# Kernel tuning notes

Measured on AMD Instinct MI355X. Metric: run time of the kernel, lower is better.

The kernel has to match this reference:

```python
"""One layer of a bidirectional hybrid encoder trunk (Hymba-style parallel head groups).

Layer (pre-RMSNorm, plain residual adds):
  x = x + 1/2 * SwiGLU_1(RMSNorm(x))                      macaron half-step FFN
  h = RMSNorm(x); P = h @ w_in                             single combined input projection
      P[:, :, :1536]  -> Hyena group   (v, x1, x2; 512 channels = 8 channel groups of 64)
      P[:, :, 1536:]  -> attention group (q, k, v; 8 heads x 64)
  y_hy = x2 * (H2 * (x1 * (H1 * v)))                       order-2 Hyena, bidirectional long convs
  y_at = mixture of dilated sliding-window attentions with ALiBi, merged by softmax denominators
  x = x + concat(RMSNorm(y_hy), RMSNorm(y_at)) @ w_out     single output projection
  x = x + 1/2 * SwiGLU_2(RMSNorm(x))                      macaron half-step FFN
  out = RMSNorm(x)
Input x: (BATCH, SEQ, D_MODEL) float32. Output: (BATCH, SEQ, D_MODEL).
"""
import math
import jax, jax.numpy as jnp
from jax import lax
import numpy as np

D_MODEL = 1024
BATCH = 8
SEQ = 2048
DEPTH = 1

D_MIX = D_MODEL
D_HYENA = D_MIX // 2
D_ATTN = D_MIX - D_HYENA
HEAD_DIM = 64
N_HEADS = D_ATTN // HEAD_DIM
HYENA_ORDER = 2
SHORT_CONV = 3
FILTER_EMB = 33
FILTER_BANDS = (FILTER_EMB - 1) // 2
FILTER_WIDTH = 64
N_DIRS = 2
DECAY_TARGET = 1e-2
FAST_DECAY_PCT = 0.3
SLOW_DECAY_PCT = 1.5
DILATED_PATTERNS = ((128, 1), (512, 4), (2048, 16))
D_FF = 2816
RMS_EPS = 1e-6
NEG_INF = -1e30


def rmsnorm(x, g):
    xf = x.astype(jnp.float32)
    y = xf * lax.rsqrt(jnp.mean(xf * xf, axis=-1, keepdims=True) + RMS_EPS)
    return (y * g.astype(jnp.float32)).astype(x.dtype)


def swiglu(h, w_gate, w_up, w_down):
    return (jax.nn.silu(h @ w_gate) * (h @ w_up)) @ w_down


def alibi_slopes():
    return jnp.asarray(np.array([2.0 ** (-8.0 * (i + 1) / N_HEADS) for i in range(N_HEADS)], np.float32))


def short_conv(u, w, b):
    L = u.shape[1]
    r = SHORT_CONV // 2
    up = jnp.pad(u, ((0, 0), (r, r), (0, 0)))
    y = b
    for i in range(SHORT_CONV):
        y = y + up[:, i:i + L] * w[i]
    return y


def hyena_filters(L, fw1, fb1, fw2, fb2, fw3, fb3, fw_out, f_freq):
    t = jnp.linspace(0.0, 1.0, L, dtype=jnp.float32)[:, None]
    w = 2.0 * math.pi * jnp.arange(L, dtype=jnp.float32)[:, None] / L
    f = jnp.linspace(1e-4, FILTER_BANDS - 1, FILTER_BANDS, dtype=jnp.float32)[None, :]
    z = jnp.concatenate([t, jnp.cos(f * w), -jnp.sin(f * w)], axis=-1)
    freq = f_freq.astype(jnp.float32)
    h = jnp.sin(freq * (z @ fw1.astype(jnp.float32) + fb1.astype(jnp.float32)))
    h = jnp.sin(freq * (h @ fw2.astype(jnp.float32) + fb2.astype(jnp.float32)))
    h = jnp.sin(freq * (h @ fw3.astype(jnp.float32) + fb3.astype(jnp.float32)))
    k = (h @ fw_out.astype(jnp.float32)).reshape(L, HYENA_ORDER, N_DIRS, D_HYENA)
    max_decay = math.log(DECAY_TARGET) / FAST_DECAY_PCT
    min_decay = math.log(DECAY_TARGET) / SLOW_DECAY_PCT
    deltas = jnp.linspace(min_decay, max_decay, D_HYENA, dtype=jnp.float32)
    decay = jnp.exp(-t * jnp.abs(deltas)[None, :])
    return k * decay[:, None, None, :]


def bidir_long_conv(u, h_fwd, h_bwd, skip):
    L = u.shape[1]
    h_full = jnp.concatenate([h_fwd, jnp.zeros_like(h_fwd[:1]), h_bwd[:0:-1]], axis=0)
    Hf = jnp.fft.rfft(h_full, axis=0)
    U = jnp.fft.rfft(u, n=2 * L, axis=1)
    y = jnp.fft.irfft(U * Hf[None], n=2 * L, axis=1)[:, :L]
    return y + u * skip


def hyena_mixer(u3, conv_w, conv_b, fw1, fb1, fw2, fb2, fw3, fb3, fw_out, f_freq, f_skip):
    L = u3.shape[1]
    u = short_conv(u3.astype(jnp.float32), conv_w.astype(jnp.float32), conv_b.astype(jnp.float32))
    v, x1, x2 = jnp.split(u, 3, axis=-1)
    filt = hyena_filters(L, fw1, fb1, fw2, fb2, fw3, fb3, fw_out, f_freq)
    skip = f_skip.astype(jnp.float32)
    z = v
    for o, gate in enumerate((x1, x2)):
        z = gate * bidir_long_conv(z, filt[:, o, 0], filt[:, o, 1], skip[o])
    return z


def dilated_window_attention(q, k, v, window, dilation, slopes):
    B, S, H, Dh = q.shape
    R = window // (2 * dilation)
    Lsub = S // dilation
    nblk = -(-Lsub // R)
    Lp = nblk * R

    def to_sub(a):
        return a.reshape(B, Lsub, dilation, H, Dh).transpose(0, 2, 3, 1, 4)

    qs, ks, vs = to_sub(q), to_sub(k), to_sub(v)
    qs = jnp.pad(qs, ((0, 0), (0, 0), (0, 0), (0, Lp - Lsub), (0, 0)))
    pad_kv = ((0, 0), (0, 0), (0, 0), (R, Lp - Lsub + R), (0, 0))
    ks, vs = jnp.pad(ks, pad_kv), jnp.pad(vs, pad_kv)
    qb = qs.reshape(B, dilation, H, nblk, R, Dh)

    def band(a):
        ab = a.reshape(B, dilation, H, nblk + 2, R, Dh)
        return jnp.concatenate([ab[:, :, :, :nblk], ab[:, :, :, 1:nblk + 1], ab[:, :, :, 2:]], axis=4)

    kb, vb = band(ks), band(vs)
    scores = jnp.einsum('bdhnqc,bdhnkc->bdhnqk', qb, kb) / math.sqrt(Dh)
    qi = jnp.arange(nblk)[:, None, None] * R + jnp.arange(R)[None, :, None]
    kj = jnp.arange(nblk)[:, None, None] * R + jnp.arange(3 * R)[None, None, :] - R
    rel = kj - qi
    valid = (jnp.abs(rel) <= R) & (kj >= 0) & (kj < Lsub)
    alibi = -slopes[:, None, None, None] * (dilation * jnp.abs(rel)).astype(jnp.float32)[None]
    scores = jnp.where(valid, scores + alibi[None, None], NEG_INF)
    m = jnp.max(scores, axis=-1, keepdims=True)
    p = jnp.exp(scores - m)
    den = jnp.sum(p, axis=-1, keepdims=True)
    out = jnp.einsum('bdhnqk,bdhnkc->bdhnqc', p, vb) / den
    lse = (m + jnp.log(den))[..., 0]
    out = out.reshape(B, dilation, H, Lp, Dh)[:, :, :, :Lsub].transpose(0, 3, 1, 2, 4).reshape(B, S, H, Dh)
    lse = lse.reshape(B, dilation, H, Lp)[..., :Lsub].transpose(0, 3, 1, 2).reshape(B, S, H)
    return out, lse


def dilated_attention_mixer(a3):
    B, S, _ = a3.shape
    a3 = a3.astype(jnp.float32)
    q, k, v = [t.reshape(B, S, N_HEADS, HEAD_DIM) for t in jnp.split(a3, 3, axis=-1)]
    slopes = alibi_slopes()
    outs, lses = [], []
    for window, dilation in DILATED_PATTERNS:
        o, l = dilated_window_attention(q, k, v, window, dilation, slopes)
        outs.append(o)
        lses.append(l)
    wts = jax.nn.softmax(jnp.stack(lses, axis=0), axis=0)
    out = jnp.sum(wts[..., None] * jnp.stack(outs, axis=0), axis=0)
    return out.reshape(B, S, D_ATTN)


def setup_inputs(seed: int = 0) -> dict:
    key = jax.random.key(seed)
    ks = jax.random.split(key, 32)
    f32 = jnp.float32
    nrm = lambda k, shape, s: jax.random.normal(k, shape, f32) * s
    gain = lambda k, n: 1.0 + 0.02 * jax.random.normal(k, (n,), f32)
    D, F = D_MODEL, D_FF
    return {
        "x": jax.random.normal(ks[0], (BATCH, SEQ, D), f32),
        "ffn1_norm_g": gain(ks[1], D),
        "ffn1_w_gate": nrm(ks[2], (D, F), D ** -0.5),
        "ffn1_w_up": nrm(ks[3], (D, F), D ** -0.5),
        "ffn1_w_down": nrm(ks[4], (F, D), F ** -0.5),
        "mix_norm_g": gain(ks[5], D),
        "w_in": nrm(ks[6], (D, 3 * D_HYENA + 3 * D_ATTN), D ** -0.5),
        "hy_conv_w": nrm(ks[7], (SHORT_CONV, 3 * D_HYENA), SHORT_CONV ** -0.5),
        "hy_conv_b": nrm(ks[8], (3 * D_HYENA,), 0.02),
        "hy_filt_w1": nrm(ks[9], (FILTER_EMB, FILTER_WIDTH), FILTER_EMB ** -0.5),
        "hy_filt_b1": nrm(ks[10], (FILTER_WIDTH,), 0.1),
        "hy_filt_w2": nrm(ks[11], (FILTER_WIDTH, FILTER_WIDTH), FILTER_WIDTH ** -0.5),
        "hy_filt_b2": nrm(ks[12], (FILTER_WIDTH,), 0.1),
        "hy_filt_w3": nrm(ks[13], (FILTER_WIDTH, FILTER_WIDTH), FILTER_WIDTH ** -0.5),
        "hy_filt_b3": nrm(ks[14], (FILTER_WIDTH,), 0.1),
        "hy_filt_w_out": nrm(ks[15], (FILTER_WIDTH, HYENA_ORDER * N_DIRS * D_HYENA), 0.1 * FILTER_WIDTH ** -0.5),
        "hy_filt_freq": 1.0 + 0.1 * jax.random.normal(ks[16], (FILTER_WIDTH,), f32),
        "hy_filt_skip": nrm(ks[17], (HYENA_ORDER, D_HYENA), 0.5),
        "hy_out_norm_g": gain(ks[18], D_HYENA),
        "attn_out_norm_g": gain(ks[19], D_ATTN),
        "w_out": nrm(ks[20], (D_MIX, D), D_MIX ** -0.5),
        "ffn2_norm_g": gain(ks[21], D),
        "ffn2_w_gate": nrm(ks[22], (D, F), D ** -0.5),
        "ffn2_w_up": nrm(ks[23], (D, F), D ** -0.5),
        "ffn2_w_down": nrm(ks[24], (F, D), F ** -0.5),
        "final_norm_g": gain(ks[25], D),
    }


def reference(x, ffn1_norm_g, ffn1_w_gate, ffn1_w_up, ffn1_w_down, mix_norm_g, w_in,
              hy_conv_w, hy_conv_b, hy_filt_w1, hy_filt_b1, hy_filt_w2, hy_filt_b2,
              hy_filt_w3, hy_filt_b3, hy_filt_w_out, hy_filt_freq, hy_filt_skip,
              hy_out_norm_g, attn_out_norm_g, w_out, ffn2_norm_g, ffn2_w_gate, ffn2_w_up,
              ffn2_w_down, final_norm_g):
    for _ in range(DEPTH):
        x = x + 0.5 * swiglu(rmsnorm(x, ffn1_norm_g), ffn1_w_gate, ffn1_w_up, ffn1_w_down)
        h = rmsnorm(x, mix_norm_g)
        proj = h @ w_in
        y_hy = hyena_mixer(proj[..., :3 * D_HYENA], hy_conv_w, hy_conv_b,
                           hy_filt_w1, hy_filt_b1, hy_filt_w2, hy_filt_b2,
                           hy_filt_w3, hy_filt_b3, hy_filt_w_out, hy_filt_freq, hy_filt_skip)
        y_at = dilated_attention_mixer(proj[..., 3 * D_HYENA:])
        y = jnp.concatenate([rmsnorm(y_hy, hy_out_norm_g), rmsnorm(y_at, attn_out_norm_g)], axis=-1)
        x = x + (y.astype(x.dtype) @ w_out)
        x = x + 0.5 * swiglu(rmsnorm(x, ffn2_norm_g), ffn2_w_gate, ffn2_w_up, ffn2_w_down)
    return rmsnorm(x, final_norm_g)
```

## Files before the change

### kernel.hip

```cpp
#include <hip/hip_runtime.h>
#include <hip/hip_cooperative_groups.h>
#include <cstdio>
#include <cstdint>
namespace cg = cooperative_groups;
namespace pg8 {
#define PG8_LAS __attribute__((address_space(3)))
typedef unsigned short bf16_t;
typedef short bf16x8 __attribute__((ext_vector_type(8)));
typedef float f32x4 __attribute__((ext_vector_type(4)));
typedef unsigned u32x4 __attribute__((ext_vector_type(4)));
constexpr int BM = 256, BK = 64, HALF = 128, HTB = HALF * BK * 2  , STAGE_BYTES = 8 * HTB, NXCD = 8, WGM = 8;

__host__ __device__ __forceinline__ int lds_byte(int r, int c) { const int st = (r >> 4) * 2 + (c >> 5), rr = r & 15, cc = c & 31, ob = rr * 64 + cc * 2; return st * 1024 + (ob ^ (((ob >> 9) & 1) << 5)); }
__host__ __device__ __forceinline__ void stage_rc(int b, int& R, int& C) { const int st = b / 1024, sb = b % 1024, swz = sb ^ (((sb >> 9) & 1) << 5); R = (st >> 1) * 16 + swz / 64; C = (st & 1) * 32 + (swz % 64) / 2; }
__host__ __device__ __forceinline__ int perm32(int rho) { const int n = rho >> 4, i = rho & 15; return 8 * (i >> 2) + 4 * n + (i & 3); }

struct Unit { int pm, pn, z; };
struct Gemm { const bf16_t* A; const bf16_t* Bt; int M, N, K; const bf16_t* A2; const bf16_t* Bt2; };

struct StaticOrder {
    int nM, nN, nwg, G, c;
    __host__ __device__ void init(int M, int N, int G_, int c_) { nM = M / BM; nN = N / BM; nwg = nM * nN; G = G_; c = c_; }
    __host__ __device__ bool next(int i, Unit& u) const {
        const long L = (long)i * G + c; if (L >= nwg) return false;
// ... 212 lines not shown
    if constexpr (Epi::AFTER_DRAIN) { E.fused(acc, cur, wr, wc, fr, fq, lds, wid, lane); S.done(cur); }
#undef PG8_SA
#undef PG8_SB
#undef PG8_STAGE
#undef PG8_LDA
#undef PG8_LDB
#undef PG8_MMA
#undef PG8_WAIT_V
#undef PG8_WAIT_L
#undef PG8_BAR
#undef PG8_SCHED
}
}
constexpr int NWAVES = 8;
constexpr int M = 16384, D = 1024, FF = 2816, NBATCH = 8, SEQ = 2048, DH = 512, NQKV = 1536;
constexpr float RMS_EPS = 1e-6f;
constexpr int LDS_BYTES = 147456;
constexpr size_t MiB = 1u << 20;
constexpr size_t WS_W1A = 0, WS_W1D = 11 * MiB, WS_WIN = 17 * MiB, WS_WOUT = 23 * MiB, WS_W2A = 25 * MiB, WS_W2D = 36 * MiB;
constexpr size_t WS_XN = 42 * MiB;
constexpr size_t WS_H = 74 * MiB;
constexpr size_t WS_PT = 74 * MiB;
constexpr size_t WS_QKV = 122 * MiB;
constexpr size_t WS_YHT = 170 * MiB;
constexpr size_t WS_YA = 186 * MiB;
constexpr size_t WS_Y = 202 * MiB;
constexpr size_t WS_G = 234 * MiB;
constexpr size_t WS_SS = 242 * MiB;
constexpr size_t WS_BAR = 243 * MiB;
constexpr size_t WS_END = 244 * MiB;

#define LAS __attribute__((address_space(3)))
typedef unsigned short bf16;
typedef float f32x4 __attribute__((ext_vector_type(4)));
typedef unsigned u32x4 __attribute__((ext_vector_type(4)));
using pg8::u32x2;
typedef short bf16x8 __attribute__((ext_vector_type(8)));
typedef short s16x4 __attribute__((ext_vector_type(4)));
#define LDS_WAIT() asm volatile("s_waitcnt lgkmcnt(0)" ::: "memory")
using pg8::cvt_pk_bf16;
__device__ __forceinline__ float bf2f(unsigned v) { return __uint_as_float(v << 16); }
__device__ __forceinline__ unsigned f2bf(float f) { return cvt_pk_bf16(f, 0.f) & 0xffffu; }
__device__ __forceinline__ float wave_sum(float v) {
#pragma unroll
    for (int o = 1; o < 64; o <<= 1) v += __shfl_xor(v, o);
    return v;
}

struct Params { const float* in[26]; float* out; unsigned char* ws; };
enum { I_X = 0, I_G1, I_WG1, I_WU1, I_WD1, I_GMIX, I_WIN, I_CW, I_CB, I_FW1, I_FB1, I_FW2, I_FB2, I_FW3, I_FB3, I_FWO, I_FREQ, I_SKIP, I_GHY, I_GAT, I_WOUT, I_G2, I_WG2, I_WU2, I_WD2, I_GFIN };

__device__ __forceinline__ void p0_transpose_item(const float* W, int K, int N, bf16* WT, int k0, int n0, int drow0, LAS float* scr, int lane) {
    float tv[32];
    const float* wp = W + (size_t)(k0 + (lane >> 5)) * N + n0 + (lane & 31);
#pragma unroll
    for (int i = 0; i < 32; ++i) tv[i] = wp[(size_t)(2 * i) * N];
#pragma unroll
    for (int i = 0; i < 32; ++i) scr[(2 * i + (lane >> 5)) * 33 + (lane & 31)] = tv[i];
    LDS_WAIT();
    const int c = lane & 7;
#pragma unroll
    for (int j = 0; j < 4; ++j) { const int n = (lane >> 3) + 8 * j; const LAS float* s = scr + (8 * c) * 33 + n;
        u32x4 o; o.x = cvt_pk_bf16(s[0 * 33], s[1 * 33]); o.y = cvt_pk_bf16(s[2 * 33], s[3 * 33]); o.z = cvt_pk_bf16(s[4 * 33], s[5 * 33]); o.w = cvt_pk_bf16(s[6 * 33], s[7 * 33]);
        *(u32x4*)(WT + (size_t)(drow0 + n) * K + k0 + 8 * c) = o; }
    LDS_WAIT();
}
__device__ __forceinline__ void p0_transpose_mat(const float* W, int K, int N, bf16* WT, int mode, int item, LAS float* scr, int lane) {
    const int nblk = N / 32, kb = item / nblk, nb = item % nblk, n0 = 32 * nb;
    const int drow0 = mode == 0 ? n0 : (256 * (n0 / 128) + (n0 % 128) + (mode == 2 ? 128 : 0));
    p0_transpose_item(W, K, N, WT, 64 * kb, n0, drow0, scr, lane);
}
__device__ __forceinline__ void rms_row_to_bf16(const float* xrow, const float* g, bf16* orow, int lane) {
    const f32x4* xr = (const f32x4*)xrow + lane; const f32x4* gr = (const f32x4*)g + lane;
    f32x4 v[4]; float s = 0.f;
#pragma unroll
    for (int j = 0; j < 4; ++j) { v[j] = xr[64 * j]; s += (v[j].x * v[j].x + v[j].y * v[j].y) + (v[j].z * v[j].z + v[j].w * v[j].w); }
    const float rstd = 1.0f / sqrtf(wave_sum(s) * (1.f / D) + RMS_EPS);
    u32x2* o8 = (u32x2*)orow + lane;
#pragma unroll
    for (int j = 0; j < 4; ++j) { const f32x4 gv = gr[64 * j]; u32x2 w; w.x = cvt_pk_bf16(v[j].x * rstd * gv.x, v[j].y * rstd * gv.y); w.y = cvt_pk_bf16(v[j].z * rstd * gv.z, v[j].w * rstd * gv.w); o8[64 * j] = w; }
}
__device__ __forceinline__ void rms_row_to_f32_ss(const float* xrow, const float* g, float* orow, float ss, int lane) {
    const f32x4* xr = (const f32x4*)xrow + lane; const f32x4* gr = (const f32x4*)g + lane;
    const float rstd = 1.0f / sqrtf(ss * (1.f / D) + RMS_EPS);
    f32x4* o = (f32x4*)orow + lane;
#pragma unroll
    for (int j = 0; j < 4; ++j) { const f32x4 gv = gr[64 * j]; o[64 * j] = xr[64 * j] * rstd * gv; }
}
__device__ __forceinline__ void rms_row_to_f32(const float* xrow, const float* g, float* orow, int lane) {
    const f32x4* xr = (const f32x4*)xrow + lane; const f32x4* gr = (const f32x4*)g + lane;
    f32x4 v[4]; float s = 0.f;
#pragma unroll
    for (int j = 0; j < 4; ++j) { v[j] = xr[64 * j]; s += (v[j].x * v[j].x + v[j].y * v[j].y) + (v[j].z * v[j].z + v[j].w * v[j].w); }
    const float rstd = 1.0f / sqrtf(wave_sum(s) * (1.f / D) + RMS_EPS);
    f32x4* o = (f32x4*)orow + lane;
#pragma unroll
    for (int j = 0; j < 4; ++j) { const f32x4 gv = gr[64 * j]; o[64 * j] = v[j] * rstd * gv; }
}

__device__ __forceinline__ void filt_gen(const Params& p, LAS unsigned char* lds, int tid) {
    const int wave = tid >> 6, j = tid & 63;
    LAS float* zb = (LAS float*)lds + wave * 192; LAS float* ha = zb + 64; LAS float* hb = zb + 128;
    LAS float* w1l = (LAS float*)(lds + 8192); LAS float* w2l = w1l + 33 * 64; LAS float* w3l = w2l + 64 * 64; LAS float* h3l = w3l + 64 * 64;
    bf16* G = (bf16*)(p.ws + WS_G);
    for (int i = tid; i < 33 * 64; i += NWAVES * 64) w1l[i] = p.in[I_FW1][i];
    for (int i = tid; i < 64 * 64; i += NWAVES * 64) { w2l[i] = p.in[I_FW2][i]; w3l[i] = p.in[I_FW3][i]; }
    const float fq = p.in[I_FREQ][j], b1 = p.in[I_FB1][j], b2 = p.in[I_FB2][j], b3 = p.in[I_FB3][j];
    __syncthreads();
    for (int base = blockIdx.x * 8; base < SEQ; base += gridDim.x * 8) {
        const int pos = base + wave;
        const float tl = (float)pos / 2047.0f, w = (6.283185307179586f * (float)pos) / 2048.0f;
        if (j < 33) { float z; if (j == 0) z = tl; else { const int i = (j - 1) & 15; const float f = 1e-4f + (float)i * ((15.0f - 1e-4f) / 15.0f); z = (j <= 16) ? cosf(f * w) : -sinf(f * w); } zb[j] = z; }
        __syncthreads();
        { float a = b1;
#pragma unroll
          for (int i = 0; i < 33; ++i) a += zb[i] * w1l[i * 64 + j];
          ha[j] = sinf(fq * a); }
        __syncthreads();
        { float a = b2;
#pragma unroll
          for (int i = 0; i < 64; ++i) a += ha[i] * w2l[i * 64 + j];
          hb[j] = sinf(fq * a); }
        __syncthreads();
        { float a = b3;
#pragma unroll
          for (int i = 0; i < 64; ++i) a += hb[i] * w3l[i * 64 + j];
          h3l[wave * 64 + j] = sinf(fq * a); }
        __syncthreads();
        float acc[4][8];
#pragma unroll
        for (int q = 0; q < 4; ++q)
#pragma unroll
            for (int pp = 0; pp < 8; ++pp) acc[q][pp] = 0.f;
        const float* wo = p.in[I_FWO] + tid;
#pragma unroll 2
        for (int j4 = 0; j4 < 16; ++j4) {
            f32x4 hv[8];
#pragma unroll
            for (int pp = 0; pp < 8; ++pp) hv[pp] = *(const LAS f32x4*)(h3l + pp * 64 + 4 * j4);
#pragma unroll
            for (int q = 0; q < 4; ++q) { const float* wq = wo + (size_t)(4 * j4) * 2048 + 512 * q;
                const float w0 = wq[0], w1 = wq[2048], w2 = wq[4096], w3 = wq[6144];
#pragma unroll
                for (int pp = 0; pp < 8; ++pp) acc[q][pp] += (hv[pp].x * w0 + hv[pp].y * w1) + (hv[pp].z * w2 + hv[pp].w * w3); }
        }
#pragma unroll
        for (int q = 0; q < 4; ++q) { const int col = tid + 512 * q, o = col >> 10, dir = (col >> 9) & 1, c = col & 511;
            const float ad = 3.0701134573253943f + (float)c * ((15.350567286626972f - 3.0701134573253943f) / 511.0f);
            bf16* gp = G + (size_t)(c * 2 + o) * 4096;
            float v[8];
#pragma unroll
            for (int pp = 0; pp < 8; ++pp) v[pp] = acc[q][pp] * expf(-((float)(base + pp) / 2047.0f) * ad);
            if (dir == 0) { u32x4 w4; w4.x = cvt_pk_bf16(v[0], v[1]); w4.y = cvt_pk_bf16(v[2], v[3]); w4.z = cvt_pk_bf16(v[4], v[5]); w4.w = cvt_pk_bf16(v[6], v[7]); *(u32x4*)(gp + 2048 + base) = w4; }
            else {
#pragma unroll
                for (int pp = 0; pp < 8; ++pp) { if (base + pp > 0) gp[2048 - base - pp] = (bf16)f2bf(v[pp]); else gp[0] = 0; } }
        }
        __syncthreads();
    }
}

__device__ __forceinline__ float sconv(const bf16* row, int t, float w0, float w1, float w2, float bias) {
    float a = bias + w1 * bf2f(row[t]);
    if (t > 0) a += w0 * bf2f(row[t - 1]);
    if (t < SEQ - 1) a += w2 * bf2f(row[t + 1]);
    return a;
}
__device__ __forceinline__ void conv_unit_scalar(const Params& p, LAS unsigned char* lds, int c, int tid) {
    LAS float* g = (LAS float*)lds;
    LAS bf16* zA = (LAS bf16*)(lds + 16384);
    LAS bf16* zB = (LAS bf16*)(lds + 16384 + 32768);
    const bf16* PT = (const bf16*)(p.ws + WS_PT); const bf16* G = (const bf16*)(p.ws + WS_G); bf16* YHT = (bf16*)(p.ws + WS_YHT);
    const float* cw = p.in[I_CW]; const float* cb = p.in[I_CB];
    float x1c[4][8], x2c[4][8];
    {
        const float v0 = cw[c], v1 = cw[1536 + c], v2 = cw[3072 + c], vb = cb[c];
        const float a0 = cw[512 + c], a1 = cw[1536 + 512 + c], a2 = cw[3072 + 512 + c], ab = cb[512 + c];
        const float b0 = cw[1024 + c], b1 = cw[1536 + 1024 + c], b2 = cw[3072 + 1024 + c], bb = cb[1024 + c];
#pragma unroll
        for (int k = 0; k < 4; ++k)
#pragma unroll
            for (int b = 0; b < 8; ++b) { const int t = tid + 512 * k;
                zA[b * 2048 + t] = (bf16)f2bf(sconv(PT + (size_t)c * M + b * SEQ, t, v0, v1, v2, vb));
                x1c[k][b] = sconv(PT + (size_t)(512 + c) * M + b * SEQ, t, a0, a1, a2, ab);
                x2c[k][b] = sconv(PT + (size_t)(1024 + c) * M + b * SEQ, t, b0, b1, b2, bb); }
    }
    for (int o = 0; o < 2; ++o) {
        __syncthreads();
#pragma unroll
        for (int e = 0; e < 8; ++e) { const int idx = tid + 512 * e; g[idx] = bf2f(G[(size_t)(c * 2 + o) * 4096 + idx]); }
        __syncthreads();
        const LAS bf16* zin = o ? zB : zA;
        float acc[4][8];
#pragma unroll
        for (int k = 0; k < 4; ++k)
#pragma unroll
            for (int b = 0; b < 8; ++b) acc[k][b] = 0.f;
        for (int s = 0; s < SEQ; ++s) {
            float zv[8];
#pragma unroll
            for (int b = 0; b < 8; ++b) zv[b] = bf2f(zin[b * 2048 + s]);
#pragma unroll
            for (int k = 0; k < 4; ++k) { const float gv = g[2048 + tid + 512 * k - s];
#pragma unroll
                for (int b = 0; b < 8; ++b) acc[k][b] += gv * zv[b]; }
        }
        const float skip = p.in[I_SKIP][o * 512 + c];
#pragma unroll
        for (int k = 0; k < 4; ++k)
#pragma unroll
            for (int b = 0; b < 8; ++b) { const int t = tid + 512 * k; const float y = acc[k][b] + bf2f(zin[b * 2048 + t]) * skip;
                if (o == 0) zB[b * 2048 + t] = (bf16)f2bf(x1c[k][b] * y); else YHT[(size_t)c * M + b * SEQ + t] = (bf16)f2bf(x2c[k][b] * y); }
    }
    __syncthreads();
}
#define XB_TMO      128
#define XB_XCNT(j)  (256  + 64 * (j))
#define XB_XSUB(j)  (1280 + 64 * (j))
#define XB_XGEN(j)  (2304 + 64 * (j))
#define XB_TOP      3328
#define XB_TOPGEN   3392
#define XCD_BAR_WORDS 3456
#define XB_SPIN_CAP (1u << 18)

__device__ __forceinline__ unsigned xb_ld(unsigned* p)              { return __hip_atomic_load(p, __ATOMIC_RELAXED, __HIP_MEMORY_SCOPE_AGENT); }
__device__ __forceinline__ unsigned xb_add(unsigned* p, unsigned v) { return __hip_atomic_fetch_add(p, v, __ATOMIC_RELAXED, __HIP_MEMORY_SCOPE_AGENT); }
__device__ __forceinline__ unsigned xb_xcc_id() { return (unsigned)__builtin_amdgcn_s_getreg((3 << 11) | 20) & 0xFu; }
#define XB_SPIN(cond, bar) do { unsigned _sp = 0; while (cond) { __builtin_amdgcn_s_sleep(1); \
    if ((++_sp & 255u) == 0u) { if (xb_ld(&(bar)[XB_TMO])) break; if (_sp > XB_SPIN_CAP) { atomicAdd(&(bar)[XB_TMO], 1u); break; } } } } while (0)

struct XcdBarrier {
    unsigned* bar; unsigned x;
    volatile LAS unsigned* st;
};

__device__ __forceinline__ XcdBarrier xcd_barrier_post(unsigned* bar, volatile LAS unsigned* st) {
    XcdBarrier b; b.bar = bar; b.x = xb_xcc_id(); b.st = st;
    if (threadIdx.x == 0) (void)xb_add(&bar[XB_XCNT(b.x)], 1u);
    return b;
}
__device__ __forceinline__ void xcd_barrier_complete(unsigned* bar, unsigned x, unsigned& nloc, unsigned& nx) {
    const unsigned G = gridDim.x * gridDim.y * gridDim.z;
    unsigned sum, cnt, mine, sp = 0u;
    for (;;) {
        sum = 0u; cnt = 0u; mine = 0u;
#pragma unroll
        for (unsigned j = 0; j < 16; ++j) { const unsigned c = xb_ld(&bar[XB_XCNT(j)]); sum += c; cnt += (c > 0u) ? 1u : 0u; mine = (j == x) ? c : mine; }
        if (sum == G) break;
        __builtin_amdgcn_s_sleep(1);
        if ((++sp & 255u) == 0u) { if (xb_ld(&bar[XB_TMO])) break; if (sp > XB_SPIN_CAP) { atomicAdd(&bar[XB_TMO], 1u); break; } }
    }
    nloc = mine > 0u ? mine : 1u; nx = cnt > 0u ? cnt : 1u;
}

__device__ __forceinline__ void xcd_barrier(const XcdBarrier& b) {
    asm volatile("s_waitcnt vmcnt(0)" ::: "memory");
    __syncthreads();
    if (threadIdx.x == 0) {
        unsigned* bar = b.bar;
        __builtin_amdgcn_s_waitcnt(0);
        unsigned nloc = b.st[0], nx = b.st[1];
        if (nloc == 0u) { xcd_barrier_complete(bar, b.x, nloc, nx); b.st[0] = nloc; b.st[1] = nx; }
        const unsigned old = xb_add(&bar[XB_XSUB(b.x)], 1u);
        const unsigned gen = old / nloc;
        if (old + 1u == (gen + 1u) * nloc) {
            __builtin_amdgcn_fence(__ATOMIC_RELEASE, "agent");
            asm volatile("s_waitcnt vmcnt(0)" ::: "memory");
            const unsigned og = xb_add(&bar[XB_TOP], 1u);
            const unsigned tg = og / nx;
            if (og + 1u == (tg + 1u) * nx) xb_add(&bar[XB_TOPGEN], 1u);
            else XB_SPIN(xb_ld(&bar[XB_TOPGEN]) == tg, bar);
            __builtin_amdgcn_fence(__ATOMIC_ACQUIRE, "agent");
            xb_add(&bar[XB_XGEN(b.x)], 1u);
            asm volatile("s_waitcnt vmcnt(0)" ::: "memory");
        } else {
            XB_SPIN(xb_ld(&bar[XB_XGEN(b.x)]) == gen, bar);
            __builtin_amdgcn_fence(__ATOMIC_ACQUIRE, "agent");
            asm volatile("s_waitcnt vmcnt(0)" ::: "memory");
        }
    }
    __syncthreads();
}
constexpr int CV_GCS = 8224, CV_ZBLK = 79, CV_ZA = 8 * CV_GCS, CV_ZB = CV_ZA + CV_ZBLK * 512;
static_assert(CV_ZB + CV_ZBLK * 512 <= LDS_BYTES - 64, "conv LDS map");
__device__ __forceinline__ void conv_build_gc(LAS unsigned char* lds, int tid, const u32x4 lo, const u32x4 hi) {
    const unsigned d[8] = {lo.x, lo.y, lo.z, lo.w, hi.x, hi.y, hi.z, hi.w};
#pragma unroll
    for (int s = 0; s < 8; ++s) {
        unsigned w[4];
#pragma unroll
        for (int j = 0; j < 4; ++j) { const int x = 8 + s - 2 * j, m = x >> 1;
            if (x & 1) w[j] = __builtin_amdgcn_alignbit(d[m], d[m], 16);
            else w[j] = (d[m] & 0xffffu) | (d[m - 1] & 0xffff0000u); }
        *(LAS u32x4*)(lds + s * CV_GCS + tid * 16) = (u32x4){w[0], w[1], w[2], w[3]};
    }
}
__device__ __forceinline__ void conv_mma(LAS unsigned char* lds, int zoff, int wave, int lane, f32x4 (&acc)[4][2]) {
    const int fr = lane & 15, fq = lane >> 4;
    const int Dlo = 8 * wave - 63, Dhi = 8 * wave + 7;
    const LAS unsigned char* ap = lds + (fr & 7) * CV_GCS + (8 * fq - 8 * (fr >> 3) + 2048) * 2 - 64 * Dlo;
    const LAS unsigned char* zp = lds + zoff + ((fr >> 3) + 7 + 8 * wave - Dlo) * 512 + (fr & 7) * 64 + fq * 16;
#pragma unroll
    for (int jt = 0; jt < 4; ++jt) { acc[jt][0] = (f32x4){0.f, 0.f, 0.f, 0.f}; acc[jt][1] = (f32x4){0.f, 0.f, 0.f, 0.f}; }
    bf16x8 a0 = *(const LAS bf16x8*)ap, a1 = *(const LAS bf16x8*)(ap - 32), bv[4];
#pragma unroll
    for (int jt = 0; jt < 4; ++jt) bv[jt] = *(const LAS bf16x8*)(zp + 1024 * jt);
#pragma unroll 2
    for (int i = 0; i <= Dhi - Dlo; ++i) {
        const int in = i < Dhi - Dlo ? i + 1 : i;
        const bf16x8 na0 = *(const LAS bf16x8*)(ap - 64 * in), na1 = *(const LAS bf16x8*)(ap - 64 * in - 32);
        bf16x8 nb[4];
#pragma unroll
        for (int jt = 0; jt < 4; ++jt) nb[jt] = *(const LAS bf16x8*)(zp + 1024 * jt - 512 * in);
#pragma unroll
        for (int jt = 0; jt < 4; ++jt) {
            acc[jt][0] = __builtin_amdgcn_mfma_f32_16x16x32_bf16(a0, bv[jt], acc[jt][0], 0, 0, 0);
            acc[jt][1] = __builtin_amdgcn_mfma_f32_16x16x32_bf16(a1, bv[jt], acc[jt][1], 0, 0, 0); }
        a0 = na0; a1 = na1;
#pragma unroll
        for (int jt = 0; jt < 4; ++jt) bv[jt] = nb[jt];
    }
}
__device__ __forceinline__ f32x4 sconv4(const bf16* row, int t0, float w0, float w1, float w2, float bias) {
    const u32x2 v = *(const u32x2*)(row + t0);
    const float c0 = bf2f(v.x & 0xffffu), c1 = bf2f(v.x >> 16), c2 = bf2f(v.y & 0xffffu), c3 = bf2f(v.y >> 16);
    const float pm = t0 > 0 ? bf2f(row[t0 - 1]) : 0.f, pp = t0 + 4 < SEQ ? bf2f(row[t0 + 4]) : 0.f;
    f32x4 o; o.x = bias + w0 * pm + w1 * c0 + w2 * c1; o.y = bias + w0 * c0 + w1 * c1 + w2 * c2; o.z = bias + w0 * c1 + w1 * c2 + w2 * c3; o.w = bias + w0 * c2 + w1 * c3 + w2 * pp;
    return o;
}
__device__ __forceinline__ void conv_unit_mfma(const Params& p, LAS unsigned char* lds, int c, int tid) {
    const int lane = tid & 63, wave = __builtin_amdgcn_readfirstlane(tid >> 6), fr = lane & 15, fq = lane >> 4, nb = fr >> 3, b = fr & 7;
    const bf16* PT = (const bf16*)(p.ws + WS_PT); const bf16* G = (const bf16*)(p.ws + WS_G); bf16* YHT = (bf16*)(p.ws + WS_YHT);
    const float* cw = p.in[I_CW]; const float* cb = p.in[I_CB];
    u32x4 glo[2], ghi[2];
#pragma unroll
    for (int o = 0; o < 2; ++o) { const bf16* gp = G + (size_t)(c * 2 + o) * 4096 + 4088 - 8 * tid; glo[o] = *(const u32x4*)gp;
        if (tid > 0) ghi[o] = *(const u32x4*)(gp + 8); else { unsigned zz; asm volatile("v_mov_b32 %0, 0" : "=v"(zz)); ghi[o] = (u32x4){zz, zz, zz, zz}; } }
    __syncthreads();
    { unsigned zz; asm volatile("v_mov_b32 %0, 0" : "=v"(zz));
#pragma unroll
        for (int k = 0; k < 2; ++k) { const int q = tid + 512 * k; if (q < 960) { const int z = q >= 480, r = q - 480 * z;
            *(LAS u32x4*)(lds + (z ? CV_ZB : CV_ZA) + (r < 224 ? r * 16 : 71 * 512 + (r - 224) * 16)) = (u32x4){zz, zz, zz, zz}; } } }
    f32x4 x1c[4][2], x2c[4][2];
    {
        const float v0 = cw[c], v1 = cw[1536 + c], v2 = cw[3072 + c], vb = cb[c];
        const float a0 = cw[512 + c], a1 = cw[1536 + 512 + c], a2 = cw[3072 + 512 + c], ab = cb[512 + c];
        const float b0 = cw[1024 + c], b1 = cw[1536 + 1024 + c], b2 = cw[3072 + 1024 + c], bb = cb[1024 + c];
#pragma unroll
        for (int jt = 0; jt < 4; ++jt)
#pragma unroll
            for (int h = 0; h < 2; ++h) { const int P = 8 * wave + 2 * jt + nb, t0 = 32 * P + 16 * h + 4 * fq;
                const f32x4 v = sconv4(PT + (size_t)c * M + b * SEQ, t0, v0, v1, v2, vb);
                u32x2 w; w.x = cvt_pk_bf16(v.x, v.y); w.y = cvt_pk_bf16(v.z, v.w);
                *(LAS u32x2*)(lds + CV_ZA + (P + 7) * 512 + b * 64 + (16 * h + 4 * fq) * 2) = w;
                x1c[jt][h] = sconv4(PT + (size_t)(512 + c) * M + b * SEQ, t0, a0, a1, a2, ab);
                x2c[jt][h] = sconv4(PT + (size_t)(1024 + c) * M + b * SEQ, t0, b0, b1, b2, bb); }
    }
#pragma unroll
    for (int o = 0; o < 2; ++o) {
        if (o == 1) __syncthreads();
        conv_build_gc(lds, tid, glo[o], ghi[o]);
        __syncthreads();
        f32x4 acc[4][2];
        const int zoff = o ? CV_ZB : CV_ZA;
        conv_mma(lds, zoff, wave, lane, acc);
        const float skip = p.in[I_SKIP][o * 512 + c];
#pragma unroll
        for (int jt = 0; jt < 4; ++jt)
#pragma unroll
            for (int h = 0; h < 2; ++h) { const int P = 8 * wave + 2 * jt + nb, t0 = 32 * P + 16 * h + 4 * fq;
                const u32x2 zi = *(const LAS u32x2*)(lds + zoff + (P + 7) * 512 + b * 64 + (16 * h + 4 * fq) * 2);
                f32x4 y; y.x = acc[jt][h].x + bf2f(zi.x & 0xffffu) * skip; y.y = acc[jt][h].y + bf2f(zi.x >> 16) * skip; y.z = acc[jt][h].z + bf2f(zi.y & 0xffffu) * skip; y.w = acc[jt][h].w + bf2f(zi.y >> 16) * skip;
                const f32x4 gate = o ? x2c[jt][h] : x1c[jt][h]; y = y * gate;
                u32x2 w; w.x = cvt_pk_bf16(y.x, y.y); w.y = cvt_pk_bf16(y.z, y.w);
                if (o == 0) *(LAS u32x2*)(lds + CV_ZB + (P + 7) * 512 + b * 64 + (16 * h + 4 * fq) * 2) = w;
                else *(u32x2*)(YHT + (size_t)c * M + b * SEQ + t0) = w; }
    }
}
typedef short v4i16_t __attribute__((ext_vector_type(4)));
__device__ __forceinline__ s16x4 vtr(const LAS unsigned char* p) { return __builtin_bit_cast(s16x4, __builtin_amdgcn_ds_read_tr16_b64_v4i16((LAS v4i16_t*)p)); }
constexpr int ATT_VROW = 144;
constexpr int ATT_WAVE_LDS = 32 * ATT_VROW;
constexpr int ATT_NPAIR = 23;
__device__ __forceinline__ void att_pair_params(int pi, int tq0, int& st, int& kb) {
    if (pi < 5) { st = 16; kb = tq0 - 1024 + 512 * pi; }
    else if (pi < 11) { st = 4; kb = tq0 - 256 + 128 * (pi - 5); }
    else { st = 1; kb = tq0 - 64 + 32 * (pi - 11); }
}
__device__ __forceinline__ void att_load(const bf16* QKVb, int h, int st, int kb, int lane, bf16x8 (&kf)[2][2], u32x4 (&vv)[4]) {
    const int fr = lane & 15, fq = lane >> 4;
#pragma unroll
    for (int ab = 0; ab < 2; ++ab) { int tk = kb + st * (16 * ab + fr); tk = tk < 0 ? 0 : (tk > SEQ - 1 ? SEQ - 1 : tk);
        const bf16* kp = QKVb + (size_t)tk * NQKV + 512 + h * 64 + 8 * fq;
        kf[ab][0] = *(const bf16x8*)kp; kf[ab][1] = *(const bf16x8*)(kp + 32); }
#pragma unroll
    for (int e = 0; e < 4; ++e) { int tk = kb + st * (8 * e + (lane >> 3)); tk = tk < 0 ? 0 : (tk > SEQ - 1 ? SEQ - 1 : tk);
        vv[e] = *(const u32x4*)(QKVb + (size_t)tk * NQKV + 1024 + h * 64 + (lane & 7) * 8); }
}
struct AttState { float m, lpart; f32x4 oacc[4]; };
__device__ __forceinline__ void att_compute(AttState& S, LAS unsigned char* vl, int st, int kb, int tq, int lane, float slope2, const bf16x8 (&qf)[2], const bf16x8 (&kf)[2][2], const u32x4 (&vv)[4]) {
    const int fr = lane & 15, fq = lane >> 4;
    const float LOG2E = 1.4426950408889634f, NEG = -1e30f, sc2 = 0.125f * LOG2E;
    f32x4 s[2];
#pragma unroll
    for (int ab = 0; ab < 2; ++ab) { s[ab] = (f32x4){0.f, 0.f, 0.f, 0.f};
        s[ab] = __builtin_amdgcn_mfma_f32_16x16x32_bf16(kf[ab][0], qf[0], s[ab], 0, 0, 0);
        s[ab] = __builtin_amdgcn_mfma_f32_16x16x32_bf16(kf[ab][1], qf[1], s[ab], 0, 0, 0); }
#pragma unroll
    for (int e = 0; e < 4; ++e) *(LAS u32x4*)(vl + (8 * e + (lane >> 3)) * ATT_VROW + (lane & 7) * 16) = vv[e];
    float sv[8]; float mx = NEG;
#pragma unroll
    for (int ab = 0; ab < 2; ++ab)
#pragma unroll
        for (int r = 0; r < 4; ++r) { const int tk = kb + st * (16 * ab + 4 * fq + r); const int dl = tk - tq, adl = dl < 0 ? -dl : dl;
            const bool valid = ((unsigned)tk < (unsigned)SEQ) && (adl <= 64 * st);
            const float x = s[ab][r] * sc2 - slope2 * (float)adl; sv[ab * 4 + r] = valid ? x : NEG; mx = fmaxf(mx, sv[ab * 4 + r]); }
    mx = fmaxf(mx, __shfl_xor(mx, 16)); mx = fmaxf(mx, __shfl_xor(mx, 32));
    const float mnew = fmaxf(S.m, mx), alpha = __builtin_amdgcn_exp2f(S.m - mnew); S.m = mnew;
    float pv[8], ps = 0.f;
#pragma unroll
    for (int i = 0; i < 8; ++i) { pv[i] = sv[i] > -1e29f ? __builtin_amdgcn_exp2f(sv[i] - mnew) : 0.f; ps += pv[i]; }
    S.lpart = S.lpart * alpha + ps;
#pragma unroll
    for (int mt = 0; mt < 4; ++mt) S.oacc[mt] = S.oacc[mt] * alpha;
    u32x4 pw; pw.x = cvt_pk_bf16(pv[0], pv[1]); pw.y = cvt_pk_bf16(pv[2], pv[3]); pw.z = cvt_pk_bf16(pv[4], pv[5]); pw.w = cvt_pk_bf16(pv[6], pv[7]);
    const bf16x8 pb = __builtin_bit_cast(bf16x8, pw);
    LDS_WAIT();
    const LAS unsigned char* va = vl + (4 * fq + (fr >> 2)) * ATT_VROW + (fr & 3) * 8;
#pragma unroll
    for (int mt = 0; mt < 4; ++mt) { const s16x4 lo = vtr(va + mt * 32), hi = vtr(va + 16 * ATT_VROW + mt * 32);
        const bf16x8 vf = (bf16x8){lo[0], lo[1], lo[2], lo[3], hi[0], hi[1], hi[2], hi[3]};
        S.oacc[mt] = __builtin_amdgcn_mfma_f32_16x16x32_bf16(vf, pb, S.oacc[mt], 0, 0, 0); }
    LDS_WAIT();
}
__device__ __forceinline__ void attn_item(const Params& p, LAS unsigned char* vl, int item, int lane) {
    const int rcls = item & 15, stile = (item >> 4) & 7, h = (item >> 7) & 7, b = item >> 10;
    const int fr = lane & 15, fq = lane >> 4;
    const bf16* QKVb = (const bf16*)(p.ws + WS_QKV) + (size_t)b * SEQ * NQKV;
    const int tq0 = 256 * stile + rcls, tq = tq0 + 16 * fr;
    bf16x8 qf[2];
    { const bf16* qp = QKVb + (size_t)tq * NQKV + h * 64 + 8 * fq; qf[0] = *(const bf16x8*)qp; qf[1] = *(const bf16x8*)(qp + 32); }
    const float slope2 = __builtin_amdgcn_exp2f(-(float)(h + 1)) * 1.4426950408889634f;
    AttState S; S.m = -1e30f; S.lpart = 0.f;
#pragma unroll
    for (int mt = 0; mt < 4; ++mt) S.oacc[mt] = (f32x4){0.f, 0.f, 0.f, 0.f};
    bf16x8 k0[2][2], k1[2][2], k2[2][2]; u32x4 v0[4], v1[4], v2[4];
    int st, kb;
#define ATT_LOAD(pi, kf, vv) do { att_pair_params((pi), tq0, st, kb); att_load(QKVb, h, st, kb, lane, kf, vv); } while (0)
#define ATT_COMP(pi, kf, vv) do { att_pair_params((pi), tq0, st, kb); att_compute(S, vl, st, kb, tq, lane, slope2, qf, kf, vv); } while (0)
    ATT_LOAD(0, k0, v0); ATT_LOAD(1, k1, v1);
    for (int pi = 0; pi < 21; pi += 3) {
        ATT_LOAD(pi + 2, k2, v2); ATT_COMP(pi, k0, v0);
        ATT_LOAD(pi + 3, k0, v0); ATT_COMP(pi + 1, k1, v1);
        ATT_LOAD(pi + 4, k1, v1); ATT_COMP(pi + 2, k2, v2);
    }
    ATT_COMP(21, k0, v0); ATT_COMP(22, k1, v1);
#undef ATT_LOAD
#undef ATT_COMP
    float l = S.lpart; l += __shfl_xor(l, 16); l += __shfl_xor(l, 32);
    const float inv = 1.0f / l;
    bf16* yp = (bf16*)(p.ws + WS_YA) + (size_t)(b * SEQ + tq) * DH + h * 64 + 4 * fq;
#pragma unroll
    for (int mt = 0; mt < 4; ++mt) { u32x2 w; w.x = cvt_pk_bf16(S.oacc[mt][0] * inv, S.oacc[mt][1] * inv); w.y = cvt_pk_bf16(S.oacc[mt][2] * inv, S.oacc[mt][3] * inv); *(u32x2*)(yp + 16 * mt) = w; }
}

__device__ __forceinline__ void mixnorm_unit(const Params& p, LAS unsigned char* lds, int unit, int tid) {
    constexpr int RS = 136;
    const int m0 = unit * 64, lane = tid & 63, wave = tid >> 6;
    const bf16* YHT = (const bf16*)(p.ws + WS_YHT); const bf16* YA = (const bf16*)(p.ws + WS_YA); bf16* Y = (bf16*)(p.ws + WS_Y);
    __syncthreads();
    { const u32x4* src = (const u32x4*)(YHT + (size_t)tid * M + m0);
#pragma unroll
        for (int q = 0; q < 8; ++q) { const u32x4 v = src[q]; LAS unsigned* d = (LAS unsigned*)(lds + tid * RS + q * 16); d[0] = v.x; d[1] = v.y; d[2] = v.z; d[3] = v.w; } }
    __syncthreads();
    const float* ghy = p.in[I_GHY]; const float* gat = p.in[I_GAT];
    for (int k = 0; k < 8; ++k) {
        const int tok = 8 * wave + k, mrow = m0 + tok;
        float v[8]; float s = 0.f;
#pragma unroll
        for (int q = 0; q < 4; ++q) { const int c = 2 * lane + 128 * q;
            v[2 * q] = bf2f(*(const LAS bf16*)(lds + c * RS + tok * 2)); v[2 * q + 1] = bf2f(*(const LAS bf16*)(lds + (c + 1) * RS + tok * 2));
            s += v[2 * q] * v[2 * q] + v[2 * q + 1] * v[2 * q + 1]; }
        const float rstd = 1.0f / sqrtf(wave_sum(s) * (1.f / DH) + RMS_EPS);
#pragma unroll
        for (int q = 0; q < 4; ++q) { const int c = 2 * lane + 128 * q;
            *(unsigned*)(Y + (size_t)mrow * D + c) = cvt_pk_bf16(v[2 * q] * rstd * ghy[c], v[2 * q + 1] * rstd * ghy[c + 1]); }
        const u32x4 a = *(const u32x4*)(YA + (size_t)mrow * DH + 8 * lane);
        float w[8]; w[0] = bf2f(a.x & 0xffffu); w[1] = bf2f(a.x >> 16); w[2] = bf2f(a.y & 0xffffu); w[3] = bf2f(a.y >> 16); w[4] = bf2f(a.z & 0xffffu); w[5] = bf2f(a.z >> 16); w[6] = bf2f(a.w & 0xffffu); w[7] = bf2f(a.w >> 16);
        float s2 = 0.f;
#pragma unroll
        for (int e = 0; e < 8; ++e) s2 += w[e] * w[e];
        const float rstd2 = 1.0f / sqrtf(wave_sum(s2) * (1.f / DH) + RMS_EPS);
        const f32x4 g0 = *(const f32x4*)(gat + 8 * lane), g1 = *(const f32x4*)(gat + 8 * lane + 4);
        u32x4 o; o.x = cvt_pk_bf16(w[0] * rstd2 * g0.x, w[1] * rstd2 * g0.y); o.y = cvt_pk_bf16(w[2] * rstd2 * g0.z, w[3] * rstd2 * g0.w);
        o.z = cvt_pk_bf16(w[4] * rstd2 * g1.x, w[5] * rstd2 * g1.y); o.w = cvt_pk_bf16(w[6] * rstd2 * g1.z, w[7] * rstd2 * g1.w);
        *(u32x4*)(Y + (size_t)mrow * D + DH + 8 * lane) = o;
    }
}

__device__ __forceinline__ int launder(int v) { asm volatile("" : "+v"(v)); return v; }
__global__ void __launch_bounds__(NWAVES * 64, 2) fwd_kernel(Params p) {
    extern __shared__ __attribute__((aligned(16))) unsigned char lds_raw[];
    LAS unsigned char* lds = (LAS unsigned char*)lds_raw;
    cg::grid_group grid = cg::this_grid();
#define TID() launder((int)threadIdx.x)
#define WAVE() __builtin_amdgcn_readfirstlane((int)(threadIdx.x >> 6))
#define GW() (bx * NWAVES + WAVE())
    const int G = gridDim.x, bx = blockIdx.x;
    const int NGW = G * NWAVES;
    unsigned char* ws = p.ws;
    volatile LAS unsigned* MISC = (volatile LAS unsigned*)(lds + LDS_BYTES - 64);
    unsigned* barw = (unsigned*)(ws + WS_BAR);
    if (threadIdx.x < 16) MISC[threadIdx.x] = 0u;
    if (bx == 0) for (int i = threadIdx.x; i < XCD_BAR_WORDS; i += NWAVES * 64) __hip_atomic_store(barw + i, 0u, __ATOMIC_RELAXED, __HIP_MEMORY_SCOPE_AGENT);
    __syncthreads();
    bf16* W1A = (bf16*)(ws + WS_W1A); bf16* W1D = (bf16*)(ws + WS_W1D); bf16* WIN = (bf16*)(ws + WS_WIN); bf16* WOUT = (bf16*)(ws + WS_WOUT);
    bf16* W2A = (bf16*)(ws + WS_W2A); bf16* W2D = (bf16*)(ws + WS_W2D); bf16* XN = (bf16*)(ws + WS_XN); bf16* HB = (bf16*)(ws + WS_H);
    float* SS = (float*)(ws + WS_SS);
    bf16* PT = (bf16*)(ws + WS_PT); bf16* QKV = (bf16*)(ws + WS_QKV); bf16* Y = (bf16*)(ws + WS_Y);

    {
        const int lane = TID() & 63, gw = GW();
        LAS float* scr = (LAS float*)(lds + WAVE() * 16384);
        constexpr int I_UP = 16 * 88, I_DN = 44 * 32, I_IN = 16 * 96, I_OUT = 16 * 32;
        constexpr int NITEMS = 2 * (2 * I_UP + I_DN) + I_IN + I_OUT;
        for (int it = gw; it < NITEMS; it += NGW) {
            int r = it;
            if (r < I_UP) { p0_transpose_mat(p.in[I_WG1], D, FF, W1A, 1, r, scr, lane); continue; } r -= I_UP;
            if (r < I_UP) { p0_transpose_mat(p.in[I_WU1], D, FF, W1A, 2, r, scr, lane); continue; } r -= I_UP;
            if (r < I_DN) { p0_transpose_mat(p.in[I_WD1], FF, D, W1D, 0, r, scr, lane); continue; } r -= I_DN;
            if (r < I_UP) { p0_transpose_mat(p.in[I_WG2], D, FF, W2A, 1, r, scr, lane); continue; } r -= I_UP;
            if (r < I_UP) { p0_transpose_mat(p.in[I_WU2], D, FF, W2A, 2, r, scr, lane); continue; } r -= I_UP;
            if (r < I_DN) { p0_transpose_mat(p.in[I_WD2], FF, D, W2D, 0, r, scr, lane); continue; } r -= I_DN;
            if (r < I_IN) { p0_transpose_mat(p.in[I_WIN], D, 3072, WIN, 0, r, scr, lane); continue; } r -= I_IN;
            p0_transpose_mat(p.in[I_WOUT], D, D, WOUT, 0, r, scr, lane);
        }
        { const int ln = TID() & 63; for (int m = gw; m < M; m += NGW) rms_row_to_bf16(p.in[I_X] + (size_t)m * D, p.in[I_G1], XN + (size_t)m * D, ln); }
        { float* ss = (float*)(ws + WS_SS); for (int i = bx * NWAVES * 64 + (int)threadIdx.x; i < 3 * M; i += G * NWAVES * 64) ss[i] = 0.f; }
        __syncthreads();
        filt_gen(p, lds, TID());
    }
    grid.sync();
    const XcdBarrier bar = xcd_barrier_post(barw, MISC + 8);
    {
        pg8::Gemm g{XN, W1A, M, 2 * FF, D, nullptr, nullptr}; pg8::StaticOrder S; S.init(M, 2 * FF, G, bx);
        pg8::EpiSwiglu E{HB, FF, nullptr};
        pg8::gemm_phase<pg8::EpiSwiglu, pg8::StaticOrder, true, true>(lds, g, S, E);
    }
    xcd_barrier(bar);
    {
        pg8::Gemm g{HB, W1D, M, D, FF, nullptr, nullptr}; pg8::StaticOrder S; S.init(M, D, G, bx);
        pg8::EpiResid E{p.in[I_X], p.out, D, 0.5f, XN, p.in[I_GMIX], SS};
        pg8::gemm_phase<pg8::EpiResid, pg8::StaticOrder, true, true>(lds, g, S, E);
    }
    xcd_barrier(bar);
    {
        pg8::Gemm g{WIN, XN, 0, 0, D, XN, WIN + (size_t)NQKV * D}; pg8::WinOrder S; S.init(G, bx);
        pg8::EpiStore2 E{PT, M, QKV, NQKV, SS};
        pg8::gemm_phase<pg8::EpiStore2, pg8::WinOrder, true, true>(lds, g, S, E);
    }
    xcd_barrier(bar);
    { const int td = TID(); for (int c = bx; c < DH; c += G) conv_unit_mfma(p, lds, c, td); }
    __syncthreads();
    { const int ln = TID() & 63, vb = (G % 8 == 0) ? (bx % 8) * (G / 8) + bx / 8 : bx, gwv = vb * NWAVES + WAVE();
      for (int it = gwv; it < 8192; it += NGW) attn_item(p, lds + WAVE() * ATT_WAVE_LDS, it, ln); }
    xcd_barrier(bar);
    { const int td = TID(); for (int u = bx; u < M / 64; u += G) mixnorm_unit(p, lds, u, td); }
    __syncthreads();
    xcd_barrier(bar);
    {
        pg8::Gemm g{Y, WOUT, M, D, D, nullptr, nullptr}; pg8::StaticOrder S; S.init(M, D, G, bx);
        pg8::EpiResid E{p.out, p.out, D, 1.0f, XN, p.in[I_G2], SS + M};
        pg8::gemm_phase<pg8::EpiResid, pg8::StaticOrder, true, true>(lds, g, S, E);
    }
    xcd_barrier(bar);
    {
        pg8::Gemm g{XN, W2A, M, 2 * FF, D, nullptr, nullptr}; pg8::StaticOrder S; S.init(M, 2 * FF, G, bx);
        pg8::EpiSwiglu E{HB, FF, SS + M};
        pg8::gemm_phase<pg8::EpiSwiglu, pg8::StaticOrder, true, true>(lds, g, S, E);
    }
    xcd_barrier(bar);
    {
        pg8::Gemm g{HB, W2D, M, D, FF, nullptr, nullptr}; pg8::StaticOrder S; S.init(M, D, G, bx);
        pg8::EpiResid E{p.out, p.out, D, 0.5f, nullptr, nullptr, SS + 2 * M};
        pg8::gemm_phase<pg8::EpiResid, pg8::StaticOrder, true, true>(lds, g, S, E);
    }
    xcd_barrier(bar);
    { const int ln = TID() & 63, gw = GW(); for (int m = gw; m < M; m += NGW) rms_row_to_f32_ss(p.out + (size_t)m * D, p.in[I_GFIN], p.out + (size_t)m * D, __hip_atomic_load(SS + 2 * M + m, __ATOMIC_RELAXED, __HIP_MEMORY_SCOPE_AGENT), ln); }
}

extern "C" void kernel_launch(void* const* d_in, const int* in_sizes, int n_in, void* d_out, int out_size, void* d_ws, size_t ws_size, hipStream_t stream) {
    static int grid = 0;
    if (grid == 0) {
        if (n_in != 26 || in_sizes[0] != M * D || out_size != M * D || ws_size < WS_END) { fprintf(stderr, "kernel_launch: unexpected shapes (n_in %d, in0 %d, out %d, ws %zu)\n", n_in, n_in > 0 ? in_sizes[0] : -1, out_size, ws_size); grid = -1; return; }
        int dev = 0, cus = 0, per_cu = 0;
        hipGetDevice(&dev); hipDeviceGetAttribute(&cus, hipDeviceAttributeMultiprocessorCount, dev);
        if (hipFuncSetAttribute((const void*)fwd_kernel, hipFuncAttributeMaxDynamicSharedMemorySize, LDS_BYTES) != hipSuccess) { fprintf(stderr, "kernel_launch: hipFuncSetAttribute failed\n"); grid = -1; return; }
        if (hipOccupancyMaxActiveBlocksPerMultiprocessor(&per_cu, (const void*)fwd_kernel, NWAVES * 64, LDS_BYTES) != hipSuccess || per_cu < 1) { fprintf(stderr, "kernel_launch: occupancy query says %d blocks per CU\n", per_cu); (void)hipGetLastError(); grid = -1; return; }
        grid = cus;
    }
    if (grid < 0) return;
    Params prm{};
    for (int i = 0; i < 26; ++i) prm.in[i] = (const float*)d_in[i];
    prm.out = (float*)d_out; prm.ws = (unsigned char*)d_ws;
    void* args[] = {&prm};
    hipError_t e = hipLaunchCooperativeKernel((const void*)fwd_kernel, dim3(grid), dim3(NWAVES * 64), args, LDS_BYTES, stream);
    if (e != hipSuccess) fprintf(stderr, "kernel_launch: cooperative launch failed: %s (grid %d)\n", hipGetErrorString(e), grid);
}
```

Before: 1.088 ms.

## Defer late weight transposes into first-GEMM tail blocks; pipeline conv MFMA B loads

```diff
diff --git a/kernel.hip b/kernel.hip
--- a/kernel.hip
+++ b/kernel.hip
@@ -538,24 +538,22 @@
     const LAS unsigned char* zp = lds + zoff + ((fr >> 3) + 7 + 8 * wave - Dlo) * 512 + (fr & 7) * 64 + fq * 16;
 #pragma unroll
     for (int jt = 0; jt < 4; ++jt) { acc[jt][0] = (f32x4){0.f, 0.f, 0.f, 0.f}; acc[jt][1] = (f32x4){0.f, 0.f, 0.f, 0.f}; }
-    bf16x8 a0 = *(const LAS bf16x8*)ap, a1 = *(const LAS bf16x8*)(ap - 32), bv[4];
-#pragma unroll
-    for (int jt = 0; jt < 4; ++jt) bv[jt] = *(const LAS bf16x8*)(zp + 1024 * jt);
+    bf16x8 a0 = *(const LAS bf16x8*)ap, a1 = *(const LAS bf16x8*)(ap - 32), bE[4], bO[4];
+#pragma unroll
+    for (int jt = 0; jt < 4; ++jt) { bE[jt] = *(const LAS bf16x8*)(zp + 1024 * jt); bO[jt] = *(const LAS bf16x8*)(zp + 1024 * jt - 512); }
+    constexpr int NI = 71;
+#define CV_STEP(i, bS) do { \
+        const int in_ = (i) + 1 < NI ? (i) + 1 : (i), i2_ = (i) + 2 < NI ? (i) + 2 : (i); \
+        const bf16x8 na0 = *(const LAS bf16x8*)(ap - 64 * in_), na1 = *(const LAS bf16x8*)(ap - 64 * in_ - 32); \
+        const bf16x8 nb0 = *(const LAS bf16x8*)(zp - 512 * i2_); \
+        _Pragma("unroll") for (int jt = 0; jt < 4; ++jt) { \
+            acc[jt][0] = __builtin_amdgcn_mfma_f32_16x16x32_bf16(a0, bS[jt], acc[jt][0], 0, 0, 0); \
+            acc[jt][1] = __builtin_amdgcn_mfma_f32_16x16x32_bf16(a1, bS[jt], acc[jt][1], 0, 0, 0); } \
+        a0 = na0; a1 = na1; bS[3] = bS[2]; bS[2] = bS[1]; bS[1] = bS[0]; bS[0] = nb0; } while (0)
 #pragma unroll 2
-    for (int i = 0; i <= Dhi - Dlo; ++i) {
-        const int in = i < Dhi - Dlo ? i + 1 : i;
-        const bf16x8 na0 = *(const LAS bf16x8*)(ap - 64 * in), na1 = *(const LAS bf16x8*)(ap - 64 * in - 32);
-        bf16x8 nb[4];
-#pragma unroll
-        for (int jt = 0; jt < 4; ++jt) nb[jt] = *(const LAS bf16x8*)(zp + 1024 * jt - 512 * in);
-#pragma unroll
-        for (int jt = 0; jt < 4; ++jt) {
-            acc[jt][0] = __builtin_amdgcn_mfma_f32_16x16x32_bf16(a0, bv[jt], acc[jt][0], 0, 0, 0);
-            acc[jt][1] = __builtin_amdgcn_mfma_f32_16x16x32_bf16(a1, bv[jt], acc[jt][1], 0, 0, 0); }
-        a0 = na0; a1 = na1;
-#pragma unroll
-        for (int jt = 0; jt < 4; ++jt) bv[jt] = nb[jt];
-    }
+    for (int i = 0; i < NI - 1; i += 2) { CV_STEP(i, bE); CV_STEP(i + 1, bO); }
+    CV_STEP(NI - 1, bE);
+#undef CV_STEP
 }
 __device__ __forceinline__ f32x4 sconv4(const bf16* row, int t0, float w0, float w1, float w2, float bias) {
     const u32x2 v = *(const u32x2*)(row + t0);
@@ -758,18 +756,10 @@
     {
         const int lane = TID() & 63, gw = GW();
         LAS float* scr = (LAS float*)(lds + WAVE() * 16384);
-        constexpr int I_UP = 16 * 88, I_DN = 44 * 32, I_IN = 16 * 96, I_OUT = 16 * 32;
-        constexpr int NITEMS = 2 * (2 * I_UP + I_DN) + I_IN + I_OUT;
-        for (int it = gw; it < NITEMS; it += NGW) {
-            int r = it;
-            if (r < I_UP) { p0_transpose_mat(p.in[I_WG1], D, FF, W1A, 1, r, scr, lane); continue; } r -= I_UP;
-            if (r < I_UP) { p0_transpose_mat(p.in[I_WU1], D, FF, W1A, 2, r, scr, lane); continue; } r -= I_UP;
-            if (r < I_DN) { p0_transpose_mat(p.in[I_WD1], FF, D, W1D, 0, r, scr, lane); continue; } r -= I_DN;
-            if (r < I_UP) { p0_transpose_mat(p.in[I_WG2], D, FF, W2A, 1, r, scr, lane); continue; } r -= I_UP;
-            if (r < I_UP) { p0_transpose_mat(p.in[I_WU2], D, FF, W2A, 2, r, scr, lane); continue; } r -= I_UP;
-            if (r < I_DN) { p0_transpose_mat(p.in[I_WD2], FF, D, W2D, 0, r, scr, lane); continue; } r -= I_DN;
-            if (r < I_IN) { p0_transpose_mat(p.in[I_WIN], D, 3072, WIN, 0, r, scr, lane); continue; } r -= I_IN;
-            p0_transpose_mat(p.in[I_WOUT], D, D, WOUT, 0, r, scr, lane);
+        constexpr int I_UP = 16 * 88;
+        for (int it = gw; it < 2 * I_UP; it += NGW) {
+            if (it < I_UP) p0_transpose_mat(p.in[I_WG1], D, FF, W1A, 1, it, scr, lane);
+            else p0_transpose_mat(p.in[I_WU1], D, FF, W1A, 2, it - I_UP, scr, lane);
         }
         { const int ln = TID() & 63; for (int m = gw; m < M; m += NGW) rms_row_to_bf16(p.in[I_X] + (size_t)m * D, p.in[I_G1], XN + (size_t)m * D, ln); }
         { float* ss = (float*)(ws + WS_SS); for (int i = bx * NWAVES * 64 + (int)threadIdx.x; i < 3 * M; i += G * NWAVES * 64) ss[i] = 0.f; }
@@ -782,6 +772,22 @@
         pg8::Gemm g{XN, W1A, M, 2 * FF, D, nullptr, nullptr}; pg8::StaticOrder S; S.init(M, 2 * FF, G, bx);
         pg8::EpiSwiglu E{HB, FF, nullptr};
         pg8::gemm_phase<pg8::EpiSwiglu, pg8::StaticOrder, true, true>(lds, g, S, E);
+    }
+    {
+        constexpr int I_UP = 16 * 88, I_DN = 44 * 32, I_IN = 16 * 96, I_OUT = 16 * 32, NLATE = 2 * I_DN + 2 * I_UP + I_IN + I_OUT;
+        const int nshort = G - (1408 % G == 0 ? 0 : 1408 % G), first = G - nshort;
+        if (bx >= first) {
+            const int lane = TID() & 63; LAS float* scr = (LAS float*)(lds + WAVE() * 16384);
+            for (int it = (bx - first) * NWAVES + WAVE(); it < NLATE; it += nshort * NWAVES) {
+                int r = it;
+                if (r < I_DN) { p0_transpose_mat(p.in[I_WD1], FF, D, W1D, 0, r, scr, lane); continue; } r -= I_DN;
+                if (r < I_IN) { p0_transpose_mat(p.in[I_WIN], D, 3072, WIN, 0, r, scr, lane); continue; } r -= I_IN;
+                if (r < I_OUT) { p0_transpose_mat(p.in[I_WOUT], D, D, WOUT, 0, r, scr, lane); continue; } r -= I_OUT;
+                if (r < I_UP) { p0_transpose_mat(p.in[I_WG2], D, FF, W2A, 1, r, scr, lane); continue; } r -= I_UP;
+                if (r < I_UP) { p0_transpose_mat(p.in[I_WU2], D, FF, W2A, 2, r, scr, lane); continue; } r -= I_UP;
+                p0_transpose_mat(p.in[I_WD2], FF, D, W2D, 0, r, scr, lane);
+            }
+        }
     }
     xcd_barrier(bar);
     {
```

New measurement: 1.069 ms. Within noise of the previous version (-1.8%).
